# Optimization experiments

Hardware: AMD Instinct MI355X
Metric: run time of the kernel (lower is better)

## Reference

```python
import math
import jax, jax.numpy as jnp
from jax import lax
import numpy as np

D_MODEL = 1024
BATCH = 8
SEQ = 4096
DEPTH = 4
DEC_BATCH = 8
DEC_SEQ = 16
PAST_LEN = 2048

CHUNK = 64
EPS = 1e-6
N_AB = (DEPTH + 1) // 2
N_C = DEPTH // 2
DN_HEADS = 8
DN_DK = 64
DN_DV = 64
CONV_W = 4
DN_QKV = DN_HEADS * (2 * DN_DK + DN_DV)
GLA_HEADS = 8
GLA_DK = 32
GLA_DV = 64
GLA_RANK = 16
GLA_NORMALIZER = 16.0
AB_SIZES = (DN_HEADS * DN_DK, DN_HEADS * DN_DK, DN_HEADS * DN_DV,
            DN_HEADS, DN_HEADS, DN_HEADS * DN_DV,
            GLA_HEADS * GLA_DK, GLA_HEADS * GLA_DK, GLA_HEADS * GLA_DV,
            GLA_RANK, GLA_HEADS * GLA_DV)
AB_IN = sum(AB_SIZES)
AB_MIX = DN_HEADS * DN_DV + GLA_HEADS * GLA_DV
C_HEADS = 16
C_HD = 64
C_BAND_CHUNKS = 8
C_PAST = C_BAND_CHUNKS * CHUNK
C_BAND = C_PAST + CHUNK
MAX_REL = 128
D_FF = ((8 * D_MODEL // 3 + 255) // 256) * 256


def _rmsnorm(x, g):
    xf = x.astype(jnp.float32)
    y = xf * lax.rsqrt(jnp.mean(xf * xf, axis=-1, keepdims=True) + EPS)
    return (y * g.astype(jnp.float32)).astype(x.dtype)


def _l2norm(x):
    return x * lax.rsqrt(jnp.sum(x * x, axis=-1, keepdims=True) + EPS)


def _split(x, sizes):
    return jnp.split(x, [int(s) for s in np.cumsum(sizes)[:-1]], axis=-1)


def _causal_conv(x, buf, w):
    L = x.shape[1]
    xp = jnp.concatenate([buf.astype(x.dtype), x], axis=1)
    y = xp[:, 0:L] * w[0]
    for i in range(1, CONV_W):
        y = y + xp[:, i:i + L] * w[i]
    return jax.nn.silu(y), xp[:, L:]


def _chunks(x, c):
    b, l, h = x.shape[:3]
    x = x.reshape((b, l // c, c, h) + tuple(x.shape[3:]))
    return jnp.moveaxis(x, (1, 3), (0, 2))


def _unchunks(o):
    n, b, h, c, d = o.shape
    return jnp.moveaxis(o, (0, 2), (1, 3)).reshape(b, n * c, h, d)


def _gated_delta(q, k, v, g, beta, s0):
    L = q.shape[1]
    c = min(CHUNK, L)
    causal = jnp.tril(jnp.ones((c, c), dtype=bool))
    strict = jnp.tril(jnp.ones((c, c), dtype=bool), -1)
    eye = jnp.eye(c, dtype=jnp.float32)

    def step(s, inp):
        qc, kc, vc, gc, bc = inp
        gcum = jnp.cumsum(gc, axis=-1)
        decay = jnp.exp(jnp.where(causal, gcum[..., :, None] - gcum[..., None, :], -jnp.inf))
        kb = kc * bc[..., None]
        a = jnp.where(strict, jnp.einsum('bhid,bhjd->bhij', kb, kc) * decay, 0.0)
        rhs = jnp.concatenate([vc * bc[..., None], kb * jnp.exp(gcum)[..., None]], axis=-1)
        sol = lax.linalg.triangular_solve(eye + a, rhs, left_side=True, lower=True)
        dv = vc.shape[-1]
        u, wk = sol[..., :dv], sol[..., dv:]
        v_new = u - jnp.einsum('bhcd,bhde->bhce', wk, s)
        o = (jnp.einsum('bhcd,bhde->bhce', qc * jnp.exp(gcum)[..., None], s)
             + jnp.einsum('bhij,bhje->bhie', jnp.einsum('bhid,bhjd->bhij', qc, kc) * decay, v_new))
        glast = gcum[..., -1:]
        s = (s * jnp.exp(glast)[..., None]
             + jnp.einsum('bhcd,bhce->bhde', kc * jnp.exp(glast - gcum)[..., None], v_new))
        return s, o

    xs = (_chunks(q, c), _chunks(k, c), _chunks(v, c), _chunks(g, c), _chunks(beta, c))
    s, o = lax.scan(step, s0.astype(jnp.float32), xs)
    return _unchunks(o), s


def _gla(q, k, v, gk, s0):
    L = q.shape[1]
    c = min(CHUNK, L)
    causal = jnp.tril(jnp.ones((c, c), dtype=bool))

    def step(s, inp):
        qc, kc, vc, gc = inp
        b = jnp.cumsum(gc, axis=2)
        o_inter = jnp.einsum('bhcd,bhde->bhce', qc * jnp.exp(b), s)
        diff = b[:, :, :, None, :] - b[:, :, None, :, :]
        decay = jnp.exp(jnp.where(causal[:, :, None], diff, -jnp.inf))
        a = jnp.einsum('bhid,bhjd,bhijd->bhij', qc, kc, decay)
        o = o_inter + jnp.einsum('bhij,bhje->bhie', a, vc)
        blast = b[:, :, -1:, :]
        s = (s * jnp.exp(blast[:, :, 0, :])[..., None]
             + jnp.einsum('bhcd,bhce->bhde', kc * jnp.exp(blast - b), vc))
        return s, o

    xs = (_chunks(q, c), _chunks(k, c), _chunks(v, c), _chunks(gk, c))
    s, o = lax.scan(step, s0.astype(jnp.float32), xs)
    return _unchunks(o), s


def _ab_mixer(h, conv_buf, dn_s0, gla_s0, w_in, conv_w, a_log, dt_bias, dn_onorm,
              gk_w2, gk_b, gla_onorm, w_out):
    B, L, _ = h.shape
    f32 = jnp.float32
    proj = h @ w_in
    qkv_raw, dn_a, dn_b, dn_gate, gla_q, gla_k, gla_v, gla_lr, gla_gate = _split(
        proj, (DN_QKV,) + AB_SIZES[3:])
    qkv, conv_new = _causal_conv(qkv_raw, conv_buf, conv_w)
    dq, dk, dv = _split(qkv, (DN_HEADS * DN_DK, DN_HEADS * DN_DK, DN_HEADS * DN_DV))
    q = _l2norm(dq.reshape(B, L, DN_HEADS, DN_DK).astype(f32)) * (DN_DK ** -0.5)
    k = _l2norm(dk.reshape(B, L, DN_HEADS, DN_DK).astype(f32))
    v = dv.reshape(B, L, DN_HEADS, DN_DV).astype(f32)
    beta = jax.nn.sigmoid(dn_b.astype(f32))
    g = -jnp.exp(a_log.astype(f32)) * jax.nn.softplus(dn_a.astype(f32) + dt_bias.astype(f32))
    o_dn, dn_s = _gated_delta(q, k, v, g, beta, dn_s0)
    o_dn = _rmsnorm(o_dn, dn_onorm) * jax.nn.silu(dn_gate.reshape(B, L, DN_HEADS, DN_DV).astype(f32))
    q2 = gla_q.reshape(B, L, GLA_HEADS, GLA_DK).astype(f32) * (GLA_DK ** -0.5)
    k2 = gla_k.reshape(B, L, GLA_HEADS, GLA_DK).astype(f32)
    v2 = gla_v.reshape(B, L, GLA_HEADS, GLA_DV).astype(f32)
    glog = jax.nn.log_sigmoid((gla_lr @ gk_w2 + gk_b).astype(f32)) / GLA_NORMALIZER
    glog = glog.reshape(B, L, GLA_HEADS, GLA_DK)
    o_gla, gla_s = _gla(q2, k2, v2, glog, gla_s0)
    o_gla = _rmsnorm(o_gla, gla_onorm) * jax.nn.silu(gla_gate.reshape(B, L, GLA_HEADS, GLA_DV).astype(f32))
    o = jnp.concatenate([o_dn.reshape(B, L, -1), o_gla.reshape(B, L, -1)], axis=-1).astype(h.dtype)
    return o @ w_out, conv_new, dn_s, gla_s


def _rel_bias(table, rel):
    return table[:, jnp.clip(rel, -MAX_REL, MAX_REL) + MAX_REL].astype(jnp.float32)


def _band_attn_prompt(q, k, v, table):
    B, L, H, hd = q.shape
    n = L // CHUNK
    zpad = jnp.zeros((B, C_PAST, H, hd), k.dtype)
    kp = jnp.concatenate([zpad, k], axis=1)
    vp = jnp.concatenate([zpad, v], axis=1)
    qi = jnp.arange(CHUNK)
    kj = jnp.arange(C_BAND)
    bias = _rel_bias(table, qi[:, None] + C_PAST - kj[None, :])
    qc = jnp.moveaxis(q.reshape(B, n, CHUNK, H, hd), 1, 0)

    def one(args):
        c, qb = args
        kb = lax.dynamic_slice_in_dim(kp, c * CHUNK, C_BAND, axis=1)
        vb = lax.dynamic_slice_in_dim(vp, c * CHUNK, C_BAND, axis=1)
        valid = (c * CHUNK - C_PAST + kj) >= 0
        s = jnp.einsum('bqhd,bkhd->bhqk', qb, kb).astype(jnp.float32) * (hd ** -0.5) + bias
        p = jax.nn.softmax(jnp.where(valid, s, -jnp.inf), axis=-1).astype(vb.dtype)
        return jnp.einsum('bhqk,bkhd->bqhd', p, vb)

    o = lax.map(one, (jnp.arange(n), qc))
    return jnp.moveaxis(o, 0, 1).reshape(B, L, H * hd)


def _band_attn_sample(q, k, v, k_cache, v_cache, table):
    B, L, H, hd = q.shape
    nc = k_cache.shape[1]
    kk = jnp.concatenate([k_cache.astype(k.dtype), k], axis=1)
    vv = jnp.concatenate([v_cache.astype(v.dtype), v], axis=1)
    qpos = PAST_LEN + jnp.arange(L)
    kpos = jnp.concatenate([PAST_LEN - nc + jnp.arange(nc), PAST_LEN + jnp.arange(L)])
    bias = _rel_bias(table, qpos[:, None] - kpos[None, :])
    qch = qpos // CHUNK
    kch = kpos // CHUNK
    valid = (kch[None, :] <= qch[:, None]) & (kch[None, :] >= qch[:, None] - C_BAND_CHUNKS)
    s = jnp.einsum('bqhd,bkhd->bhqk', q, kk).astype(jnp.float32) * (hd ** -0.5) + bias
    p = jax.nn.softmax(jnp.where(valid, s, -jnp.inf), axis=-1).astype(vv.dtype)
    return jnp.einsum('bhqk,bkhd->bqhd', p, vv).reshape(B, L, H * hd)


def _swiglu(h, w_gu, w_down):
    gate, up = jnp.split(h @ w_gu, 2, axis=-1)
    return (jax.nn.silu(gate) * up) @ w_down


def _trunk(x, conv0, dn0, gla0, ck, cv, w, prompt):
    B, L, _ = x.shape
    convs, dns, glas, ks, vs = [], [], [], [], []
    for layer in range(DEPTH):
        i = layer // 2
        if layer % 2 == 0:
            h = _rmsnorm(x, w['ab_norm'][i])
            y, cb, sd, sg = _ab_mixer(h, conv0[i], dn0[i], gla0[i], w['ab_w_in'][i], w['dn_conv_w'][i],
                                      w['dn_a_log'][i], w['dn_dt_bias'][i], w['dn_out_norm'][i],
                                      w['gla_gk_w2'][i], w['gla_gk_b'][i], w['gla_out_norm'][i],
                                      w['ab_w_out'][i])
            convs.append(cb)
            dns.append(sd)
            glas.append(sg)
        else:
            h = _rmsnorm(x, w['c_norm'][i])
            q, k, v = jnp.split(h @ w['c_w_qkv'][i], 3, axis=-1)
            q = q.reshape(B, L, C_HEADS, C_HD)
            k = k.reshape(B, L, C_HEADS, C_HD)
            v = v.reshape(B, L, C_HEADS, C_HD)
            if prompt:
                o = _band_attn_prompt(q, k, v, w['c_rel_bias'][i])
                rows = min(C_PAST, L)
                ks.append(k[:, L - rows:])
                vs.append(v[:, L - rows:])
            else:
                o = _band_attn_sample(q, k, v, ck[i], cv[i], w['c_rel_bias'][i])
                ks.append(k)
                vs.append(v)
            y = o.astype(x.dtype) @ w['c_w_out'][i]
        x = x + y.astype(x.dtype)
        x = x + _swiglu(_rmsnorm(x, w['ffn_norm'][layer]), w['ffn_w_gu'][layer],
                        w['ffn_w_down'][layer]).astype(x.dtype)
    y_out = _rmsnorm(x, w['final_norm'])
    dt = x.dtype
    return (y_out, jnp.stack(convs).astype(dt), jnp.stack(dns).astype(dt), jnp.stack(glas).astype(dt),
            jnp.stack(ks).astype(dt), jnp.stack(vs).astype(dt))


def setup_inputs(seed: int = 0) -> dict:
    key = jax.random.key(seed)
    ks = jax.random.split(key, 32)
# ... rest of the reference not shown
```

## Files before the change

### kernel.hip

```cpp
#include <hip/hip_runtime.h>
#include <hip/hip_cooperative_groups.h>
#include <cstdio>
#include <cstdint>
namespace cg = cooperative_groups;

#ifndef MK_MULTI
#define MK_MULTI 0
#endif

#ifndef REP_MIX
#define REP_MIX 1
#endif
#ifndef REP_ATT
#define REP_ATT 1
#endif
#ifndef REP_PRO
#define REP_PRO 1
#endif
#ifndef REP_PROJ
#define REP_PROJ 1
#endif
#define LAS __attribute__((address_space(3)))
#define GAS __attribute__((address_space(1)))
typedef unsigned short bf16_t;
// ... 469 lines not shown
#pragma unroll
                for (int i = 0; i < 2; ++i) { S[2 * i] = S[2 * i] * eg2 + (f32x2){kk[i][0], kk[i][1]} * dl2; S[2 * i + 1] = S[2 * i + 1] * eg2 + (f32x2){kk[i][2], kk[i][3]} * dl2; }
                const f32x2 oa = (f32x2){qq[0][0], qq[0][1]} * S[0] + (f32x2){qq[0][2], qq[0][3]} * S[1];
                const f32x2 ob = (f32x2){qq[1][0], qq[1][1]} * S[2] + (f32x2){qq[1][2], qq[1][3]} * S[3];
                const f32x2 os2 = oa + ob;
                const float o = oct_sum(os2[0] + os2[1]);
                if (dq == 0) os[tok * 64 + e] = o;
#pragma unroll
                for (int i = 0; i < 2; ++i) { kk[i] = kn[i]; qq[i] = qn[i]; }
                ve = vn; gb = gn;
            }
        }
        LDS_BARRIER();
    }
#undef DN_LOADS
    if (wid < 4) {
#pragma unroll
        for (int j = 0; j < 4; ++j) { sout[(8 * dq + 2 * j) * 64 + e] = S[j][0]; sout[(8 * dq + 2 * j + 1) * 64 + e] = S[j][1]; }
    }
    __builtin_amdgcn_s_setprio(0);
}

__device__ __forceinline__ void gla_unit(const Params& P, LAS unsigned char* lds, int li, bool sample, int b, int h, const int tid) {
    const int lane = tid & 63, wid = __builtin_amdgcn_readfirstlane(tid >> 6);
    const int L = sample ? SSEQ : SEQ, rowbase = sample ? TP + b * SSEQ : b * SEQ;
    const bf16_t* PROJ = (const bf16_t*)(P.ws + WS_R1); const float* GATES = (const float*)(P.ws + WS_GATES); bf16_t* MIX = (bf16_t*)(P.ws + WS_MIX);
    const int NC = (L + MX_CH - 1) / MX_CH;
    constexpr int SET = 3 * 4096 + 2 * 8192;
    if (wid < 4) __builtin_amdgcn_s_setprio(2);
    const int e = (wid & 3) * 16 + (lane >> 2), dq = lane & 3;
    f32x2 S[4];
    float* sout = P.out + (sample ? O_GLAS : O_GLAP) + (size_t)((li * 8 + b) * 8 + h) * 2048;
    if (wid < 4) {
        if (sample) { const float* s0 = P.in[4] + (size_t)((li * 8 + b) * 8 + h) * 2048;
#pragma unroll
            for (int j = 0; j < 4; ++j) { S[j][0] = s0[(8 * dq + 2 * j) * 64 + e]; S[j][1] = s0[(8 * dq + 2 * j + 1) * 64 + e]; } }
        else {
#pragma unroll
            for (int j = 0; j < 4; ++j) S[j] = (f32x2){0.f, 0.f}; }
    }
    const int pw = wid - 4, c = lane, c32 = lane & 31;
    float w2[16], gkb = 0.f, onorm = 0.f;
    if (wid >= 4) {
#pragma unroll
        for (int r = 0; r < 16; ++r) w2[r] = P.in[13][(size_t)(li * 16 + r) * 256 + h * 32 + c32];
        gkb = P.in[14][li * 256 + h * 32 + c32]; onorm = P.in[15][li * 64 + c];
    }
    for (int j = 0; j < NC + 2; ++j) {
        if (wid >= 4) {
            if (j < NC) {
                LAS float* qs = (LAS float*)(lds + (j & 1) * SET); LAS float* ks = qs + 1024; LAS float* gs = qs + 2048; LAS float* vs = qs + 3072;
                const int t0 = j * MX_CH + pw * 8;
                if (t0 < L) {
                    const int g4 = (lane >> 5) * 4;
                    float rv[8], rq[4], rk[4]; f32x4 lrv[4][4];
#pragma unroll
                    for (int i = 0; i < 8; ++i) rv[i] = bf2f(PROJ[(size_t)(rowbase + t0 + i) * ABIN + 2576 + h * 64 + c]);
#pragma unroll
                    for (int i = 0; i < 4; ++i) { const size_t row = (size_t)(rowbase + t0 + g4 + i); const bf16_t* pr = PROJ + row * ABIN;
                        rq[i] = bf2f(pr[2064 + h * 32 + c32]); rk[i] = bf2f(pr[2320 + h * 32 + c32]);
#pragma unroll
                        for (int r = 0; r < 4; ++r) lrv[i][r] = *(const f32x4*)(GATES + row * 32 + 16 + 4 * r); }
#pragma unroll
                    for (int i = 0; i < 8; ++i) vs[(pw * 8 + i) * 64 + c] = rv[i];
#pragma unroll
                    for (int i = 0; i < 4; ++i) {
                        const int tok = pw * 8 + g4 + i;
                        float z = gkb;
#pragma unroll
                        for (int r = 0; r < 4; ++r) z += (lrv[i][r][0] * w2[4 * r] + lrv[i][r][1] * w2[4 * r + 1]) + (lrv[i][r][2] * w2[4 * r + 2] + lrv[i][r][3] * w2[4 * r + 3]);
                        const float ls = -softplus_f(-z);
                        qs[tok * 32 + c32] = rq[i] * 0.17677669529663687f; ks[tok * 32 + c32] = rk[i]; gs[tok * 32 + c32] = __expf(ls * (1.0f / 16.0f));
                    }
                }
            }
            if (j >= 2) {
                LAS float* os = (LAS float*)(lds + (j & 1) * SET) + 3072 + 2048;
                const int t0 = (j - 2) * MX_CH + pw * 8;
                if (t0 < L) {
#pragma unroll
                    for (int i = 0; i < 8; ++i) {
                        const int tok = pw * 8 + i; const size_t row = (size_t)(rowbase + t0 + i);
                        MIX[row * DM + 512 + h * 64 + c] = (bf16_t)f2bf(os[tok * 64 + c]);
                    }
                }
            }
        } else if (j >= 1 && j <= NC) {
            LAS float* qs = (LAS float*)(lds + ((j - 1) & 1) * SET); LAS float* ks = qs + 1024; LAS float* gs = qs + 2048; LAS float* vs = qs + 3072; LAS float* os = qs + 3072 + 2048;
            const int ntok = min(MX_CH, L - (j - 1) * MX_CH);
            f32x4 kk[2], qq[2], gg[2]; float ve;
#pragma unroll
            for (int i = 0; i < 2; ++i) { kk[i] = *(const LAS f32x4*)(ks + 8 * dq + 4 * i); qq[i] = *(const LAS f32x4*)(qs + 8 * dq + 4 * i); gg[i] = *(const LAS f32x4*)(gs + 8 * dq + 4 * i); }
            ve = vs[e];
            for (int tok = 0; tok < ntok; ++tok) {
                const int tn = min(tok + 1, ntok - 1);
                f32x4 kn[2], qn[2], gn[2];
#pragma unroll
                for (int i = 0; i < 2; ++i) { kn[i] = *(const LAS f32x4*)(ks + tn * 32 + 8 * dq + 4 * i); qn[i] = *(const LAS f32x4*)(qs + tn * 32 + 8 * dq + 4 * i); gn[i] = *(const LAS f32x4*)(gs + tn * 32 + 8 * dq + 4 * i); }
                const float vn = vs[tn * 64 + e];
                const f32x2 v2 = (f32x2){ve, ve};
                f32x2 oa[2];
#pragma unroll
                for (int i = 0; i < 2; ++i) {
                    S[2 * i] = S[2 * i] * (f32x2){gg[i][0], gg[i][1]} + (f32x2){kk[i][0], kk[i][1]} * v2; S[2 * i + 1] = S[2 * i + 1] * (f32x2){gg[i][2], gg[i][3]} + (f32x2){kk[i][2], kk[i][3]} * v2;
                    oa[i] = (f32x2){qq[i][0], qq[i][1]} * S[2 * i] + (f32x2){qq[i][2], qq[i][3]} * S[2 * i + 1];
                }
                const f32x2 os2 = oa[0] + oa[1];
                const float o = quad_sum(os2[0] + os2[1]);
                if (dq == 0) os[tok * 64 + e] = o;
#pragma unroll
                for (int i = 0; i < 2; ++i) { kk[i] = kn[i]; qq[i] = qn[i]; gg[i] = gn[i]; }
                ve = vn;
            }
        }
        __syncthreads();
    }
    if (wid < 4) {
#pragma unroll
        for (int j = 0; j < 4; ++j) { sout[(8 * dq + 2 * j) * 64 + e] = S[j][0]; sout[(8 * dq + 2 * j + 1) * 64 + e] = S[j][1]; }
    }
    __builtin_amdgcn_s_setprio(0);
}

__device__ __forceinline__ void phase_fixup(const Params& P, int li, int gw, int ngw, int lane) {
    bf16_t* MIX = (bf16_t*)(P.ws + WS_MIX); const bf16_t* PROJ = (const bf16_t*)(P.ws + WS_R1);
    const float* on = (lane < 32 ? P.in[12] : P.in[15]) + li * 64 + 16 * (lane & 3);
    float g[16];
#pragma unroll
    for (int j = 0; j < 16; ++j) g[j] = on[j];
    const int gcol = (lane < 32) ? 1552 + 16 * lane : 3104 + 16 * (lane - 32);
    for (int row = gw; row < TR; row += ngw) {
        u32x4* mp = (u32x4*)(MIX + (size_t)row * DM + 16 * lane);
        const u32x4* gp = (const u32x4*)(PROJ + (size_t)row * ABIN + gcol);
        const u32x4 m0 = mp[0], m1 = mp[1], g0 = gp[0], g1 = gp[1];
        float o[16], gt[16];
#pragma unroll
        for (int j = 0; j < 4; ++j) { o[2 * j] = __builtin_bit_cast(float, m0[j] << 16); o[2 * j + 1] = __builtin_bit_cast(float, m0[j] & 0xffff0000u); o[8 + 2 * j] = __builtin_bit_cast(float, m1[j] << 16); o[8 + 2 * j + 1] = __builtin_bit_cast(float, m1[j] & 0xffff0000u);
            gt[2 * j] = __builtin_bit_cast(float, g0[j] << 16); gt[2 * j + 1] = __builtin_bit_cast(float, g0[j] & 0xffff0000u); gt[8 + 2 * j] = __builtin_bit_cast(float, g1[j] << 16); gt[8 + 2 * j + 1] = __builtin_bit_cast(float, g1[j] & 0xffff0000u); }
        float ss = 0.f;
#pragma unroll
        for (int j = 0; j < 16; ++j) ss += o[j] * o[j];
        ss = quad_sum(ss);
        const float rstd = rsqrtf(ss * (1.0f / 64.0f) + EPS);
        float r[16];
#pragma unroll
        for (int j = 0; j < 16; ++j) r[j] = o[j] * rstd * g[j] * silu_f(gt[j]);
        u32x4 w0, w1;
#pragma unroll
        for (int j = 0; j < 4; ++j) { w0[j] = pk2(r[2 * j], r[2 * j + 1]); w1[j] = pk2(r[8 + 2 * j], r[8 + 2 * j + 1]); }
        mp[0] = w0; mp[1] = w1;
    }
}

constexpr int AT_KOFF = 0, AT_VOFF = 2 * 9216, AT_TAB = 4 * 9216;
__device__ __forceinline__ int vpos(int kv) { return 16 * (kv >> 4) + 8 * ((kv >> 2) & 1) + 4 * ((kv >> 3) & 1) + (kv & 3); }
__device__ __forceinline__ void attn_prompt_unit(const Params& P, LAS unsigned char* lds, int li, int b, int h, int g4, const int tid) {
    const int lane = tid & 63, wid = __builtin_amdgcn_readfirstlane(tid >> 6), r32 = lane & 31, hi = lane >> 5;
    const bf16_t* QKV = (const bf16_t*)(P.ws + WS_R1); bf16_t* MIX = (bf16_t*)(P.ws + WS_MIX);
    const int cw = 4 * g4 + (wid >> 1);
    const size_t qrow = (size_t)b * SEQ + 256 * g4 + 32 * wid + r32;
    bf16x8 qr[4];
#pragma unroll
    for (int d0 = 0; d0 < 4; ++d0) qr[d0] = *(const bf16x8*)(QKV + qrow * NQKV + h * 64 + d0 * 16 + hi * 8);
    LAS float* tab = (LAS float*)(lds + AT_TAB);
    if (tid < 257) tab[tid] = P.in[19][(size_t)(li * 16 + h) * 257 + tid] * LOG2E;
    const int kt_lo = max(0, 4 * g4 - 8), kt_hi = 4 * g4 + 3;
    const int srow = tid & 63, sch = tid >> 6;
    const bf16_t* kvsrc = QKV + ((size_t)b * SEQ + srow) * NQKV + 1024 + h * 64 + 8 * sch;
    const int vp = vpos(srow);
    bf16x8 kreg, vreg;
#define AT_LOAD(kt) do { const bf16_t* s_ = kvsrc + (size_t)(kt) * 64 * NQKV; kreg = *(const bf16x8*)s_; vreg = *(const bf16x8*)(s_ + 1024); } while (0)
#define AT_STORE(buf) do { *(LAS bf16x8*)(lds + AT_KOFF + (buf) * 9216 + srow * 144 + sch * 16) = kreg; \
        _Pragma("unroll") for (int j_ = 0; j_ < 8; ++j_) *(LAS short*)(lds + AT_VOFF + (buf) * 9216 + (8 * sch + j_) * 144 + vp * 2) = vreg[j_]; } while (0)
    AT_LOAD(kt_lo); AT_STORE(0);
    __syncthreads();
    float m = -1e30f, l = 0.f; f32x16 o[2];
#pragma unroll
    for (int r = 0; r < 16; ++r) { o[0][r] = 0.f; o[1][r] = 0.f; }
    const float C2 = 0.125f * LOG2E;
    const int qi = 32 * (wid & 1) + r32;
    for (int kt = kt_lo; kt <= kt_hi; ++kt) {
        const int cur = (kt - kt_lo) & 1;
        if (kt < kt_hi) AT_LOAD(kt + 1);
        if (kt >= cw - 8 && kt <= cw) {
            const LAS unsigned char* Kb = lds + AT_KOFF + cur * 9216; const LAS unsigned char* Vb = lds + AT_VOFF + cur * 9216;
            f32x16 p0, p1;
#pragma unroll
            for (int r = 0; r < 16; ++r) { p0[r] = 0.f; p1[r] = 0.f; }
#pragma unroll
            for (int d0 = 0; d0 < 4; ++d0) {
                const bf16x8 a0 = *(const LAS bf16x8*)(Kb + r32 * 144 + d0 * 32 + hi * 16);
                const bf16x8 a1 = *(const LAS bf16x8*)(Kb + (32 + r32) * 144 + d0 * 32 + hi * 16);
                p0 = __builtin_amdgcn_mfma_f32_32x32x16_bf16(a0, qr[d0], p0, 0, 0, 0);
                p1 = __builtin_amdgcn_mfma_f32_32x32x16_bf16(a1, qr[d0], p1, 0, 0, 0);
            }
            const int dist = cw - kt;
            if (dist >= 3) { const float bf = tab[256];
#pragma unroll
                for (int r = 0; r < 16; ++r) { p0[r] = p0[r] * C2 + bf; p1[r] = p1[r] * C2 + bf; } }
            else {
#pragma unroll
                for (int r = 0; r < 16; ++r) { const int kv = (r & 3) + 8 * (r >> 2) + 4 * hi; const int rel = qi - kv + 64 * dist;
                    p0[r] = p0[r] * C2 + tab[min(rel, 128) + 128]; p1[r] = p1[r] * C2 + tab[min(rel - 32, 128) + 128]; } }
            float mx = p0[0];
#pragma unroll
            for (int r = 1; r < 16; ++r) mx = fmaxf(mx, p0[r]);
#pragma unroll
            for (int r = 0; r < 16; ++r) mx = fmaxf(mx, p1[r]);
            mx = fmaxf(mx, __shfl_xor(mx, 32));
            const float mn = fmaxf(m, mx), scl = __builtin_amdgcn_exp2f(m - mn); m = mn;
            float ls = 0.f;
#pragma unroll
            for (int r = 0; r < 16; ++r) { p0[r] = __builtin_amdgcn_exp2f(p0[r] - mn); p1[r] = __builtin_amdgcn_exp2f(p1[r] - mn); ls += p0[r] + p1[r]; }
            l = l * scl + ls;
#pragma unroll
            for (int r = 0; r < 16; ++r) { o[0][r] *= scl; o[1][r] *= scl; }
            u32x4 pw[4];
#pragma unroll
            for (int s = 0; s < 2; ++s) {
                pw[s] = (u32x4){pk2(p0[8 * s], p0[8 * s + 1]), pk2(p0[8 * s + 2], p0[8 * s + 3]), pk2(p0[8 * s + 4], p0[8 * s + 5]), pk2(p0[8 * s + 6], p0[8 * s + 7])};
                pw[2 + s] = (u32x4){pk2(p1[8 * s], p1[8 * s + 1]), pk2(p1[8 * s + 2], p1[8 * s + 3]), pk2(p1[8 * s + 4], p1[8 * s + 5]), pk2(p1[8 * s + 6], p1[8 * s + 7])};
            }
#pragma unroll
            for (int dh = 0; dh < 2; ++dh)
#pragma unroll
                for (int ks = 0; ks < 4; ++ks) {
                    const bf16x8 vf = *(const LAS bf16x8*)(Vb + (32 * dh + r32) * 144 + (16 * ks + 8 * hi) * 2);
                    o[dh] = __builtin_amdgcn_mfma_f32_32x32x16_bf16(vf, __builtin_bit_cast(bf16x8, pw[ks]), o[dh], 0, 0, 0);
                }
        }
        if (kt < kt_hi) AT_STORE(cur ^ 1);
        __syncthreads();
    }
#undef AT_LOAD
#undef AT_STORE
    l += __shfl_xor(l, 32);
    const float rl = 1.0f / l;
    bf16_t* op = MIX + qrow * DM + h * 64;
#pragma unroll
    for (int dh = 0; dh < 2; ++dh)
#pragma unroll
        for (int r4 = 0; r4 < 4; ++r4) {
            u32x2 w; w.x = pk2(o[dh][4 * r4] * rl, o[dh][4 * r4 + 1] * rl); w.y = pk2(o[dh][4 * r4 + 2] * rl, o[dh][4 * r4 + 3] * rl);
            *(u32x2*)(op + 32 * dh + 8 * r4 + 4 * hi) = w;
        }
}
__device__ __forceinline__ void attn_sample_unit(const Params& P, LAS unsigned char* lds, int li, int b, int h, const int tid) {
    const int lane = tid & 63, wid = tid >> 6;
    const bf16_t* QKV = (const bf16_t*)(P.ws + WS_R1); bf16_t* MIX = (bf16_t*)(P.ws + WS_MIX);
    LAS float* qs = (LAS float*)lds;
    LAS float* sc = qs + 1024;
    LAS float* tab = sc + 16 * 528;
    const size_t rb = (size_t)TP + b * SSEQ;
    for (int i = tid; i < 1024; i += 512) qs[i] = bf2f(QKV[(rb + (i >> 6)) * NQKV + h * 64 + (i & 63)]);
    if (tid < 257) tab[tid] = P.in[19][(size_t)(li * 16 + h) * 257 + tid];
    __syncthreads();
    const float* kc = P.in[5] + ((size_t)(li * 8 + b) * 512) * 1024 + h * 64;
    const float* vc = P.in[6] + ((size_t)(li * 8 + b) * 512) * 1024 + h * 64;
    for (int j = tid; j < 528; j += 512) {
        float kr[64];
        if (j < 512) {
#pragma unroll
            for (int d = 0; d < 16; ++d) { const f32x4 t = *(const f32x4*)(kc + (size_t)j * 1024 + 4 * d); kr[4 * d] = t[0]; kr[4 * d + 1] = t[1]; kr[4 * d + 2] = t[2]; kr[4 * d + 3] = t[3]; }
        } else {
#pragma unroll
            for (int d = 0; d < 64; ++d) kr[d] = bf2f(QKV[(rb + (j - 512)) * NQKV + 1024 + h * 64 + d]);
        }
        for (int q = 0; q < 16; ++q) {
            float s = 0.f;
#pragma unroll
            for (int d = 0; d < 64; ++d) s += qs[q * 64 + d] * kr[d];
            const int rel = (j < 512) ? (512 + q - j) : (q - (j - 512));
            sc[q * 528 + j] = s * 0.125f + tab[min(max(rel, -128), 128) + 128];
        }
    }
    __syncthreads();
    for (int q = 2 * wid; q < 2 * wid + 2; ++q) {
        float mx = -1e30f;
        for (int j = lane; j < 528; j += 64) mx = fmaxf(mx, sc[q * 528 + j]);
#pragma unroll
        for (int o = 1; o < 64; o <<= 1) mx = fmaxf(mx, __shfl_xor(mx, o));
        float sm = 0.f;
        for (int j = lane; j < 528; j += 64) { const float p = __expf(sc[q * 528 + j] - mx); sc[q * 528 + j] = p; sm += p; }
        sm = wave_sum(sm);
        const float inv = 1.0f / sm;
        for (int j = lane; j < 528; j += 64) sc[q * 528 + j] *= inv;
    }
    __syncthreads();
    {
        const int q = tid >> 5, d = 2 * (tid & 31);
        float a0 = 0.f, a1 = 0.f;
        for (int j = 0; j < 512; ++j) { const f32x2 v = *(const f32x2*)(vc + (size_t)j * 1024 + d); const float p = sc[q * 528 + j]; a0 += p * v[0]; a1 += p * v[1]; }
        for (int j = 0; j < 16; ++j) { const bf16_t* vp = QKV + (rb + j) * NQKV + 2048 + h * 64 + d; const float p = sc[q * 528 + 512 + j]; a0 += p * bf2f(vp[0]); a1 += p * bf2f(vp[1]); }
        *(unsigned*)(MIX + (rb + q) * DM + h * 64 + d) = pk2(a0, a1);
    }
    __syncthreads();
}

#define XB_TMO      128
#define XB_XCNT(j)  (256  + 64 * (j))
#define XB_XSUB(j)  (1280 + 64 * (j))
#define XB_XGEN(j)  (2304 + 64 * (j))
#define XB_TOP      3328
#define XB_TOPGEN   3392
#define XCD_BAR_WORDS 3456
#define XB_SPIN_CAP (1u << 20)
__device__ __forceinline__ unsigned xb_ld(unsigned* p)              { return __hip_atomic_load(p, __ATOMIC_RELAXED, __HIP_MEMORY_SCOPE_AGENT); }
__device__ __forceinline__ unsigned xb_add(unsigned* p, unsigned v) { return __hip_atomic_fetch_add(p, v, __ATOMIC_RELAXED, __HIP_MEMORY_SCOPE_AGENT); }
__device__ __forceinline__ unsigned xb_xcc_id() { return (unsigned)__builtin_amdgcn_s_getreg((3 << 11) | 20) & 0xFu; }
#define XB_SPIN(cond, bar) do { unsigned _sp = 0; while (cond) { __builtin_amdgcn_s_sleep(1); \
    if ((++_sp & 255u) == 0u) { if (xb_ld(&(bar)[XB_TMO])) break; if (_sp > XB_SPIN_CAP) { atomicAdd(&(bar)[XB_TMO], 1u); break; } } } } while (0)
struct XcdBarrier { unsigned* bar; unsigned x; volatile LAS unsigned* st; };
__device__ __forceinline__ XcdBarrier xcd_barrier_post(unsigned* bar, volatile LAS unsigned* st) {
    XcdBarrier b; b.bar = bar; b.x = xb_xcc_id(); b.st = st;
    if (threadIdx.x == 0) (void)xb_add(&bar[XB_XCNT(b.x)], 1u);
    return b;
}
__device__ __forceinline__ void xcd_barrier_complete(unsigned* bar, unsigned x, unsigned& nloc, unsigned& nx) {
    const unsigned G = gridDim.x * gridDim.y * gridDim.z;
    unsigned sum, cnt, mine, sp = 0u;
    for (;;) {
        sum = 0u; cnt = 0u; mine = 0u;
#pragma unroll
        for (unsigned j = 0; j < 16; ++j) { const unsigned c = xb_ld(&bar[XB_XCNT(j)]); sum += c; cnt += (c > 0u) ? 1u : 0u; mine = (j == x) ? c : mine; }
        if (sum == G) break;
        __builtin_amdgcn_s_sleep(1);
        if ((++sp & 255u) == 0u) { if (xb_ld(&bar[XB_TMO])) break; if (sp > XB_SPIN_CAP) { atomicAdd(&bar[XB_TMO], 1u); break; } }
    }
    nloc = mine > 0u ? mine : 1u; nx = cnt > 0u ? cnt : 1u;
}
__device__ __forceinline__ void xcd_barrier(const XcdBarrier& b) {
    asm volatile("s_waitcnt vmcnt(0)" ::: "memory");
    __syncthreads();
    if (threadIdx.x == 0) {
        unsigned* bar = b.bar;
        __builtin_amdgcn_s_waitcnt(0);
        unsigned nloc = b.st[0], nx = b.st[1];
        if (nloc == 0u) { xcd_barrier_complete(bar, b.x, nloc, nx); b.st[0] = nloc; b.st[1] = nx; }
        const unsigned old = xb_add(&bar[XB_XSUB(b.x)], 1u);
        const unsigned gen = old / nloc;
        if (old + 1u == (gen + 1u) * nloc) {
            __builtin_amdgcn_fence(__ATOMIC_RELEASE, "agent");
            asm volatile("s_waitcnt vmcnt(0)" ::: "memory");
            const unsigned og = xb_add(&bar[XB_TOP], 1u);
            const unsigned tg = og / nx;
            if (og + 1u == (tg + 1u) * nx) xb_add(&bar[XB_TOPGEN], 1u);
            else XB_SPIN(xb_ld(&bar[XB_TOPGEN]) == tg, bar);
            __builtin_amdgcn_fence(__ATOMIC_ACQUIRE, "agent");
            xb_add(&bar[XB_XGEN(b.x)], 1u);
            asm volatile("s_waitcnt vmcnt(0)" ::: "memory");
        } else {
            XB_SPIN(xb_ld(&bar[XB_XGEN(b.x)]) == gen, bar);
            __builtin_amdgcn_fence(__ATOMIC_ACQUIRE, "agent");
            asm volatile("s_waitcnt vmcnt(0)" ::: "memory");
        }
    }
    __syncthreads();
}

__global__ void __launch_bounds__(512, 2) hybrid_fwd(Params P) {
    extern __shared__ __attribute__((aligned(16))) unsigned char lds_raw[];
    LAS unsigned char* lds = (LAS unsigned char*)lds_raw;
    const int G = gridDim.x;
    volatile LAS unsigned* xst = (volatile LAS unsigned*)(lds + 131072 + 256);
    if (threadIdx.x < 2) xst[threadIdx.x] = 0u;
    __syncthreads();
    XcdBarrier xbar = xcd_barrier_post((unsigned*)(P.ws + WS_CTL), xst);
    int ph = P.ph_lo, rep = 0;
    while (ph < P.ph_hi) {
        int tid = threadIdx.x; asm volatile("" : "+v"(tid));
        int wg = blockIdx.x; asm volatile("" : "+s"(wg));
        const Params& Q = P;
        const int lane = tid & 63, wid = __builtin_amdgcn_readfirstlane(tid >> 6), gw = wg * 8 + wid, ngw = G * 8;
        unsigned char* ws = Q.ws;
        bf16_t* Xb = (bf16_t*)(ws + WS_XB); bf16_t* R1 = (bf16_t*)(ws + WS_R1); bf16_t* MIX = (bf16_t*)(ws + WS_MIX);
        float* GATES = (float*)(ws + WS_GATES); float* SSP = (float*)(ws + WS_SSP);
        int nrep = 1;
        if (ph == 0) nrep = REP_PRO; else if (ph != NPHASE - 1) { const int q_ = (ph - 1) % 11; if (q_ == 1) nrep = REP_MIX; else if (q_ == 7) nrep = REP_ATT; else if (q_ == 0 || q_ == 4 || q_ == 6 || q_ == 9) nrep = REP_PROJ; }
        if (ph == 0) phase_prologue(Q, lds, gw, ngw, wid, lane);
        else if (ph == NPHASE - 1) phase_final(Q, gw, ngw, lane);
        else {
            int layer, sub;
            { const int r_ = ph - 1, pair_ = r_ / 11, q_ = r_ % 11; if (q_ < 6) { layer = 2 * pair_; sub = (q_ < 2) ? q_ : (q_ == 2 ? 5 : q_ - 1); } else { layer = 2 * pair_ + 1; sub = q_ - 6; } }
            const int li = layer >> 1, odd = layer & 1;
            if (sub == 5) phase_fixup(Q, li, gw, ngw, lane);
            else if (sub == 1) {
                if (!odd) {
                    if (G == 256) {
                        if (wg < 128) delta_unit(Q, lds, li, false, wg >> 4, (wg >> 1) & 7, wg & 1, tid);
                        else if (wg < 192) { const int u = wg - 128; gla_unit(Q, lds, li, false, u >> 3, u & 7, tid); }
                        else { const int u = wg - 192; delta_unit(Q, lds, li, true, u >> 3, u & 7, 0, tid); delta_unit(Q, lds, li, true, u >> 3, u & 7, 1, tid); gla_unit(Q, lds, li, true, u >> 3, u & 7, tid);
                            if (layer == 0 && rep == 0) convert_mats(Q, lds, 4, 16, (wg - 192) * 8 + wid, 512, wid, lane); }
                    }
                } else {
                    for (int u = wg * 8; u < wg * 8 + 8; ++u) attn_prompt_unit(Q, lds, li, u >> 8, (u >> 4) & 15, u & 15, tid);
                    if (wg < 128) attn_sample_unit(Q, lds, li, wg >> 4, wg & 15, tid);
                }
            } else {
                pg8::Gemm g; int mode, Npos;
                g.M = TP;
                LAS unsigned long long* eap = (LAS unsigned long long*)(lds + EA_OFF);
#define EA_SET(i, p) eap[i] = (unsigned long long)(p)
                if (sub == 0) {
                    g.A = Xb; g.K = 1024;
                    if (!odd) { mode = 0; Npos = ABPAD; g.Bt = (const bf16_t*)(ws + WS_WIN + li * SZ_WIN);
                        if (tid == 0) { EA_SET(0, R1); EA_SET(1, SSP); EA_SET(2, GATES); EA_SET(3, Q.out + O_CONVP + (size_t)li * 8 * 3 * DNQKV); EA_SET(4, Q.out + O_CONVS + (size_t)li * 8 * 3 * DNQKV); } }
                    else { mode = 1; Npos = NQKV; g.Bt = (const bf16_t*)(ws + WS_WQKV + li * SZ_WQKV);
                        if (tid == 0) { EA_SET(0, R1); EA_SET(1, SSP); EA_SET(3, Q.out + O_CKP + (size_t)li * 8 * 512 * 1024); EA_SET(4, Q.out + O_CVP + (size_t)li * 8 * 512 * 1024); EA_SET(5, Q.out + O_CKS + (size_t)li * 8 * 16 * 1024); EA_SET(6, Q.out + O_CVS + (size_t)li * 8 * 16 * 1024); } }
                } else if (sub == 2) {
                    mode = 2; Npos = 1024; g.A = MIX; g.K = 1024; g.Bt = (const bf16_t*)(ws + (odd ? WS_WCOUT : WS_WOUT) + li * SZ_W1K);
                    if (tid == 0) { EA_SET(7, (layer == 0) ? Q.in[0] : Q.out); EA_SET(8, (layer == 0) ? Q.in[1] : Q.out + (size_t)TP * DM); EA_SET(9, Q.out); EA_SET(10, Xb); EA_SET(11, SSP); }
                } else if (sub == 3) {
                    mode = 3; Npos = NGU; g.A = Xb; g.K = 1024; g.Bt = (const bf16_t*)(ws + WS_WGU + layer * SZ_WGU);
                    if (tid == 0) { EA_SET(0, R1); EA_SET(1, SSP); }
                } else {
                    mode = 2; Npos = 1024; g.A = R1; g.K = DFF; g.Bt = (const bf16_t*)(ws + WS_WDN + layer * SZ_WDN);
                    if (tid == 0) { EA_SET(7, Q.out); EA_SET(8, Q.out + (size_t)TP * DM); EA_SET(9, Q.out); EA_SET(10, Xb); EA_SET(11, SSP); }
                }
#undef EA_SET
                g.N = Npos;
                __syncthreads();
                pg8::StaticOrder S; S.init(TP, Npos, G, wg);
                if (mode == 0) { small_gemm<0>(g.A, g.Bt, Npos, g.K, eap, lds, wg, G, wid, lane); Epi<0> E{eap}; pg8::gemm_phase<Epi<0>, true, true>(lds, g, S, E, tid); }
                else if (mode == 1) { small_gemm<1>(g.A, g.Bt, Npos, g.K, eap, lds, wg, G, wid, lane); Epi<1> E{eap}; pg8::gemm_phase<Epi<1>, true, true>(lds, g, S, E, tid); }
                else if (mode == 2) { small_gemm<2>(g.A, g.Bt, Npos, g.K, eap, lds, wg, G, wid, lane); Epi<2> E{eap}; pg8::gemm_phase<Epi<2>, true, true>(lds, g, S, E, tid); }
                else { small_gemm<3>(g.A, g.Bt, Npos, g.K, eap, lds, wg, G, wid, lane); Epi<3> E{eap}; pg8::gemm_phase<Epi<3>, true, true>(lds, g, S, E, tid); }
            }
        }
        if (++rep >= nrep) { rep = 0; ++ph; }
        if (ph < P.ph_hi) { if (ph == 1 && rep == 0) cg::this_grid().sync(); else xcd_barrier(xbar); }
    }
}

extern "C" void kernel_launch(void* const* d_in, const int* in_sizes, int n_in, void* d_out, int out_size, void* d_ws, size_t ws_size, hipStream_t stream) {
    static int grid = 0;
    if (grid == 0) {
        if (n_in != 25 || (size_t)out_size != O_END || ws_size < WS_END) { fprintf(stderr, "kernel_launch: unexpected sizes n_in %d out %d ws %zu (need %zu)\n", n_in, out_size, ws_size, (size_t)WS_END); grid = -1; return; }
        if (hipFuncSetAttribute((const void*)hybrid_fwd, hipFuncAttributeMaxDynamicSharedMemorySize, LDS_BYTES) != hipSuccess) { fprintf(stderr, "kernel_launch: hipFuncSetAttribute failed\n"); grid = -1; return; }
        int dev = 0, cus = 0, per_cu = 0;
        hipGetDevice(&dev); hipDeviceGetAttribute(&cus, hipDeviceAttributeMultiprocessorCount, dev);
        hipOccupancyMaxActiveBlocksPerMultiprocessor(&per_cu, (const void*)hybrid_fwd, 512, LDS_BYTES);
        (void)hipGetLastError();
        if (cus != 256 || per_cu < 1) fprintf(stderr, "kernel_launch: note: cus %d per_cu %d\n", cus, per_cu);
        grid = 256;
    }
    if (grid < 0) return;
    Params p{};
    for (int i = 0; i < 25; ++i) p.in[i] = (const float*)d_in[i];
    p.out = (float*)d_out; p.ws = (unsigned char*)d_ws;
#if MK_MULTI
    for (int ph = 0; ph < NPHASE; ++ph) { p.ph_lo = ph; p.ph_hi = ph + 1; hipLaunchKernelGGL(hybrid_fwd, dim3(grid), dim3(512), LDS_BYTES, stream, p); }
#else
    (void)hipMemsetAsync((char*)d_ws + WS_CTL, 0, CTL_BYTES, stream);
    p.ph_lo = 0; p.ph_hi = NPHASE;
    void* args[] = {&p};
    hipError_t e = hipLaunchCooperativeKernel((const void*)hybrid_fwd, dim3(grid), dim3(512), args, LDS_BYTES, stream);
    if (e != hipSuccess) fprintf(stderr, "cooperative launch failed: %s\n", hipGetErrorString(e));
#endif
}
```

Baseline: 6.084 ms.

## Fold relative-bias into MFMA accumulator init and lazily rescale chunked-attention softmax

Each workgroup now builds, once per phase, a per-head bias table in LDS. It is pre-laid-out in the MFMA accumulator layout for each of four distance classes, and it seeds the QK^T accumulators, so the per-element table lookup and clamp arithmetic in the inner loop go away. The online softmax skips the running-max rescale of the outputs unless the new tile max exceeds the old one by more than 8 (log2 units). The K/V tile loop is unrolled by two with two register sets for prefetch, and __syncthreads is replaced by an LDS barrier. The cost is about 64KB of extra LDS for the bias table and a larger wave-uniform branch per tile.

Result: no change. 6.069 ms (-0.2%).

```diff
diff --git a/kernel.hip b/kernel.hip
--- a/kernel.hip
+++ b/kernel.hip
@@ -645,8 +645,58 @@
     }
 }
 
-constexpr int AT_KOFF = 0, AT_VOFF = 2 * 9216, AT_TAB = 4 * 9216;
+constexpr int AT_KOFF = 0, AT_VOFF = 2 * 9216, AT_BIAS = 4 * 9216;
 __device__ __forceinline__ int vpos(int kv) { return 16 * (kv >> 4) + 8 * ((kv >> 2) & 1) + 4 * ((kv >> 3) & 1) + (kv & 3); }
+__device__ __forceinline__ void attn_build_bias(const Params& P, LAS unsigned char* lds, int li, int h, const int tid) {
+    const float* tb = P.in[19] + (size_t)(li * 16 + h) * 257;
+    LAS float* bt = (LAS float*)(lds + AT_BIAS);
+    for (int i = tid; i < 4 * 2 * 64 * 32; i += 512) {
+        const int r = i & 31, lane = (i >> 5) & 63, par = (i >> 11) & 1, dist = i >> 12, hi = lane >> 5, r32 = lane & 31;
+        const int kv = ((r & 3) + 8 * ((r & 15) >> 2) + 4 * hi) + 32 * (r >> 4), rel = r32 + 32 * par - kv + 64 * dist;
+        const float v = (dist == 3) ? tb[256] : tb[min(rel, 128) + 128];
+        bt[(((dist * 2 + par) * 8 + (r >> 2)) * 64 + lane) * 4 + (r & 3)] = v * 8.0f;
+    }
+}
+__device__ __forceinline__ void attn_tile(const LAS unsigned char* Kb, const LAS unsigned char* Vb, const LAS f32x4* bp, const bf16x8 (&qr)[4], f32x16 (&o)[2], float& m, float& l, int r32, int hi) {
+    const float C2 = 0.125f * LOG2E;
+    f32x16 p0, p1;
+#pragma unroll
+    for (int j = 0; j < 4; ++j) { const f32x4 t0 = bp[j * 64], t1 = bp[(4 + j) * 64];
+        p0[4 * j] = t0[0]; p0[4 * j + 1] = t0[1]; p0[4 * j + 2] = t0[2]; p0[4 * j + 3] = t0[3]; p1[4 * j] = t1[0]; p1[4 * j + 1] = t1[1]; p1[4 * j + 2] = t1[2]; p1[4 * j + 3] = t1[3]; }
+#pragma unroll
+    for (int d0 = 0; d0 < 4; ++d0) {
+        const bf16x8 a0 = *(const LAS bf16x8*)(Kb + r32 * 144 + d0 * 32 + hi * 16);
+        const bf16x8 a1 = *(const LAS bf16x8*)(Kb + (32 + r32) * 144 + d0 * 32 + hi * 16);
+        p0 = __builtin_amdgcn_mfma_f32_32x32x16_bf16(a0, qr[d0], p0, 0, 0, 0);
+        p1 = __builtin_amdgcn_mfma_f32_32x32x16_bf16(a1, qr[d0], p1, 0, 0, 0);
+    }
+    float mx = fmaxf(p0[0], p1[0]);
+#pragma unroll
+    for (int r = 1; r < 16; ++r) mx = fmaxf(mx, fmaxf(p0[r], p1[r]));
+    mx = fmaxf(mx, __shfl_xor(mx, 32)) * C2;
+    if (__any(mx > m + 8.0f)) {
+        const float mn = fmaxf(m, mx), scl = __builtin_amdgcn_exp2f(m - mn); m = mn; l *= scl;
+#pragma unroll
+        for (int r = 0; r < 16; ++r) { o[0][r] *= scl; o[1][r] *= scl; }
+    }
+    float ls = 0.f; const float nm = -m;
+#pragma unroll
+    for (int r = 0; r < 16; ++r) { p0[r] = __builtin_amdgcn_exp2f(p0[r] * C2 + nm); p1[r] = __builtin_amdgcn_exp2f(p1[r] * C2 + nm); ls += p0[r] + p1[r]; }
+    l += ls;
+    u32x4 pw[4];
+#pragma unroll
+    for (int s = 0; s < 2; ++s) {
+        pw[s] = (u32x4){pk2(p0[8 * s], p0[8 * s + 1]), pk2(p0[8 * s + 2], p0[8 * s + 3]), pk2(p0[8 * s + 4], p0[8 * s + 5]), pk2(p0[8 * s + 6], p0[8 * s + 7])};
+        pw[2 + s] = (u32x4){pk2(p1[8 * s], p1[8 * s + 1]), pk2(p1[8 * s + 2], p1[8 * s + 3]), pk2(p1[8 * s + 4], p1[8 * s + 5]), pk2(p1[8 * s + 6], p1[8 * s + 7])};
+    }
+#pragma unroll
+    for (int dh = 0; dh < 2; ++dh)
+#pragma unroll
+        for (int ks = 0; ks < 4; ++ks) {
+            const bf16x8 vf = *(const LAS bf16x8*)(Vb + (32 * dh + r32) * 144 + (16 * ks + 8 * hi) * 2);
+            o[dh] = __builtin_amdgcn_mfma_f32_32x32x16_bf16(vf, __builtin_bit_cast(bf16x8, pw[ks]), o[dh], 0, 0, 0);
+        }
+}
 __device__ __forceinline__ void attn_prompt_unit(const Params& P, LAS unsigned char* lds, int li, int b, int h, int g4, const int tid) {
     const int lane = tid & 63, wid = __builtin_amdgcn_readfirstlane(tid >> 6), r32 = lane & 31, hi = lane >> 5;
     const bf16_t* QKV = (const bf16_t*)(P.ws + WS_R1); bf16_t* MIX = (bf16_t*)(P.ws + WS_MIX);
@@ -655,75 +705,30 @@
     bf16x8 qr[4];
 #pragma unroll
     for (int d0 = 0; d0 < 4; ++d0) qr[d0] = *(const bf16x8*)(QKV + qrow * NQKV + h * 64 + d0 * 16 + hi * 8);
-    LAS float* tab = (LAS float*)(lds + AT_TAB);
-    if (tid < 257) tab[tid] = P.in[19][(size_t)(li * 16 + h) * 257 + tid] * LOG2E;
     const int kt_lo = max(0, 4 * g4 - 8), kt_hi = 4 * g4 + 3;
     const int srow = tid & 63, sch = tid >> 6;
     const bf16_t* kvsrc = QKV + ((size_t)b * SEQ + srow) * NQKV + 1024 + h * 64 + 8 * sch;
     const int vp = vpos(srow);
-    bf16x8 kreg, vreg;
-#define AT_LOAD(kt) do { const bf16_t* s_ = kvsrc + (size_t)(kt) * 64 * NQKV; kreg = *(const bf16x8*)s_; vreg = *(const bf16x8*)(s_ + 1024); } while (0)
-#define AT_STORE(buf) do { *(LAS bf16x8*)(lds + AT_KOFF + (buf) * 9216 + srow * 144 + sch * 16) = kreg; \
-        _Pragma("unroll") for (int j_ = 0; j_ < 8; ++j_) *(LAS short*)(lds + AT_VOFF + (buf) * 9216 + (8 * sch + j_) * 144 + vp * 2) = vreg[j_]; } while (0)
-    AT_LOAD(kt_lo); AT_STORE(0);
-    __syncthreads();
+    bf16x8 kA, vA, kB, vB;
+#define AT_LOAD(K_, V_, kt) do { const bf16_t* s_ = kvsrc + (size_t)(kt) * 64 * NQKV; K_ = *(const bf16x8*)s_; V_ = *(const bf16x8*)(s_ + 1024); } while (0)
+#define AT_STORE(K_, V_, buf) do { *(LAS bf16x8*)(lds + AT_KOFF + (buf) * 9216 + srow * 144 + sch * 16) = K_; \
+        _Pragma("unroll") for (int j_ = 0; j_ < 8; ++j_) *(LAS short*)(lds + AT_VOFF + (buf) * 9216 + (8 * sch + j_) * 144 + vp * 2) = V_[j_]; } while (0)
+    AT_LOAD(kA, vA, kt_lo); AT_LOAD(kB, vB, kt_lo + 1);
+    AT_STORE(kA, vA, 0);
+    LDS_BARRIER();
     float m = -1e30f, l = 0.f; f32x16 o[2];
 #pragma unroll
     for (int r = 0; r < 16; ++r) { o[0][r] = 0.f; o[1][r] = 0.f; }
-    const float C2 = 0.125f * LOG2E;
-    const int qi = 32 * (wid & 1) + r32;
-    for (int kt = kt_lo; kt <= kt_hi; ++kt) {
-        const int cur = (kt - kt_lo) & 1;
-        if (kt < kt_hi) AT_LOAD(kt + 1);
-        if (kt >= cw - 8 && kt <= cw) {
-            const LAS unsigned char* Kb = lds + AT_KOFF + cur * 9216; const LAS unsigned char* Vb = lds + AT_VOFF + cur * 9216;
-            f32x16 p0, p1;
-#pragma unroll
-            for (int r = 0; r < 16; ++r) { p0[r] = 0.f; p1[r] = 0.f; }
-#pragma unroll
-            for (int d0 = 0; d0 < 4; ++d0) {
-                const bf16x8 a0 = *(const LAS bf16x8*)(Kb + r32 * 144 + d0 * 32 + hi * 16);
-                const bf16x8 a1 = *(const LAS bf16x8*)(Kb + (32 + r32) * 144 + d0 * 32 + hi * 16);
-                p0 = __builtin_amdgcn_mfma_f32_32x32x16_bf16(a0, qr[d0], p0, 0, 0, 0);
-                p1 = __builtin_amdgcn_mfma_f32_32x32x16_bf16(a1, qr[d0], p1, 0, 0, 0);
-            }
-            const int dist = cw - kt;
-            if (dist >= 3) { const float bf = tab[256];
-#pragma unroll
-                for (int r = 0; r < 16; ++r) { p0[r] = p0[r] * C2 + bf; p1[r] = p1[r] * C2 + bf; } }
-            else {
-#pragma unroll
-                for (int r = 0; r < 16; ++r) { const int kv = (r & 3) + 8 * (r >> 2) + 4 * hi; const int rel = qi - kv + 64 * dist;
-                    p0[r] = p0[r] * C2 + tab[min(rel, 128) + 128]; p1[r] = p1[r] * C2 + tab[min(rel - 32, 128) + 128]; } }
-            float mx = p0[0];
-#pragma unroll
-            for (int r = 1; r < 16; ++r) mx = fmaxf(mx, p0[r]);
-#pragma unroll
-            for (int r = 0; r < 16; ++r) mx = fmaxf(mx, p1[r]);
-            mx = fmaxf(mx, __shfl_xor(mx, 32));
-            const float mn = fmaxf(m, mx), scl = __builtin_amdgcn_exp2f(m - mn); m = mn;
-            float ls = 0.f;
-#pragma unroll
-            for (int r = 0; r < 16; ++r) { p0[r] = __builtin_amdgcn_exp2f(p0[r] - mn); p1[r] = __builtin_amdgcn_exp2f(p1[r] - mn); ls += p0[r] + p1[r]; }
-            l = l * scl + ls;
-#pragma unroll
-            for (int r = 0; r < 16; ++r) { o[0][r] *= scl; o[1][r] *= scl; }
-            u32x4 pw[4];
-#pragma unroll
-            for (int s = 0; s < 2; ++s) {
-                pw[s] = (u32x4){pk2(p0[8 * s], p0[8 * s + 1]), pk2(p0[8 * s + 2], p0[8 * s + 3]), pk2(p0[8 * s + 4], p0[8 * s + 5]), pk2(p0[8 * s + 6], p0[8 * s + 7])};
-                pw[2 + s] = (u32x4){pk2(p1[8 * s], p1[8 * s + 1]), pk2(p1[8 * s + 2], p1[8 * s + 3]), pk2(p1[8 * s + 4], p1[8 * s + 5]), pk2(p1[8 * s + 6], p1[8 * s + 7])};
-            }
-#pragma unroll
-            for (int dh = 0; dh < 2; ++dh)
-#pragma unroll
-                for (int ks = 0; ks < 4; ++ks) {
-                    const bf16x8 vf = *(const LAS bf16x8*)(Vb + (32 * dh + r32) * 144 + (16 * ks + 8 * hi) * 2);
-                    o[dh] = __builtin_amdgcn_mfma_f32_32x32x16_bf16(vf, __builtin_bit_cast(bf16x8, pw[ks]), o[dh], 0, 0, 0);
-                }
-        }
-        if (kt < kt_hi) AT_STORE(cur ^ 1);
-        __syncthreads();
+    const LAS f32x4* btl = (const LAS f32x4*)(lds + AT_BIAS) + (wid & 1) * 512 + lane;
+    for (int kt = kt_lo; kt <= kt_hi; kt += 2) {
+        if (kt + 2 <= kt_hi) AT_LOAD(kA, vA, kt + 2);
+        if (kt >= cw - 8 && kt <= cw) attn_tile(lds + AT_KOFF, lds + AT_VOFF, btl + min(cw - kt, 3) * 1024, qr, o, m, l, r32, hi);
+        AT_STORE(kB, vB, 1);
+        LDS_BARRIER();
+        if (kt + 3 <= kt_hi) AT_LOAD(kB, vB, kt + 3);
+        if (kt + 1 >= cw - 8 && kt + 1 <= cw) attn_tile(lds + AT_KOFF + 9216, lds + AT_VOFF + 9216, btl + min(cw - kt - 1, 3) * 1024, qr, o, m, l, r32, hi);
+        if (kt + 2 <= kt_hi) AT_STORE(kA, vA, 0);
+        LDS_BARRIER();
     }
 #undef AT_LOAD
 #undef AT_STORE
@@ -886,6 +891,7 @@
                             if (layer == 0 && rep == 0) convert_mats(Q, lds, 4, 16, (wg - 192) * 8 + wid, 512, wid, lane); }
                     }
                 } else {
+                    attn_build_bias(Q, lds, li, (wg >> 1) & 15, tid);
                     for (int u = wg * 8; u < wg * 8 + 8; ++u) attn_prompt_unit(Q, lds, li, u >> 8, (u >> 4) & 15, u & 15, tid);
                     if (wg < 128) attn_sample_unit(Q, lds, li, wg >> 4, wg & 15, tid);
                 }
```
